# Kernel tuning notes

Hardware: AMD Instinct MI355X
Metric: run time of the kernel (lower is better)

## Reference

```python
"""Hybrid bidirectional encoder trunk (DEPTH layers) applied to two request groups with shared weights.

Inputs:
  x_prompt (BATCH, SEQ, D_MODEL), x_sample (DEC_BATCH, DEC_SEQ, D_MODEL)
  p_prompt (DEPTH, BATCH, SEQ, PLE_DIM), p_sample (DEPTH, DEC_BATCH, DEC_SEQ, PLE_DIM)
  weights stacked over a leading DEPTH axis.
Outputs: (y_prompt (BATCH, SEQ, D_MODEL), y_sample (DEC_BATCH, DEC_SEQ, D_MODEL)).

Each layer: one combined input projection -> three parallel token mixers
(FNet 2-D DFT, multi-scale centred pooling, Conformer conv module), each
multiplied by its own SiLU gate path, projected to D_MODEL, merged by per-channel
sigmoid gates, one output projection, DeepNorm post-LN residual, then a
Gemma-3n style gated per-layer input embedding added to the residual.
"""
import jax, jax.numpy as jnp
from jax import lax
import numpy as np

D_MODEL = 2048
BATCH = 8
SEQ = 2048
DEPTH = 4
DEC_BATCH = 2
DEC_SEQ = 8192

PLE_DIM = 256
FNET_GROUPS = 4
FNET_WIDTH = D_MODEL // 4
FNET_GROUP_DIM = FNET_WIDTH // FNET_GROUPS
POOL_WINDOWS = (2, 4, 8, 16)
POOL_GROUPS = len(POOL_WINDOWS)
POOL_WIDTH = D_MODEL // 2
POOL_GROUP_DIM = POOL_WIDTH // POOL_GROUPS
CONV_WIDTH = D_MODEL // 4
CONV_KERNEL = 31
N_BRANCHES = 3
IN_SPLITS = (FNET_WIDTH, FNET_WIDTH,
             POOL_WIDTH, POOL_WIDTH,
             2 * CONV_WIDTH, CONV_WIDTH,
             N_BRANCHES * D_MODEL)
N_IN = sum(IN_SPLITS)
IN_OFFSETS = tuple(int(o) for o in np.cumsum(IN_SPLITS)[:-1])
DEEPNORM_ALPHA = (2.0 * DEPTH) ** 0.25
DEEPNORM_BETA = (8.0 * DEPTH) ** -0.25
LN_EPS = 1e-5


def layer_norm(x, g, b):
    x32 = x.astype(jnp.float32)
    mu = jnp.mean(x32, axis=-1, keepdims=True)
    var = jnp.mean(jnp.square(x32 - mu), axis=-1, keepdims=True)
    y = (x32 - mu) * lax.rsqrt(var + LN_EPS) * g.astype(jnp.float32) + b.astype(jnp.float32)
    return y.astype(x.dtype)


def fourier_mix(u):
    bsz, s, _ = u.shape
    ug = u.reshape(bsz, s, FNET_GROUPS, FNET_GROUP_DIM).astype(jnp.float32)
    f = jnp.fft.fftn(ug, axes=(1, 3), norm="ortho").real
    return f.reshape(bsz, s, FNET_WIDTH).astype(u.dtype)


def pool_mix(u, w_grp, b_grp, scale):
    bsz, s, _ = u.shape
    ug = u.reshape(bsz, s, POOL_GROUPS, POOL_GROUP_DIM).astype(jnp.float32)
    csum = jnp.pad(lax.cumsum(ug, axis=1), ((0, 0), (1, 0), (0, 0), (0, 0)))
    t = jnp.arange(s)
    outs = []
    for gi, w in enumerate(POOL_WINDOWS):
        lo = jnp.clip(t - w // 2, 0, s)
        hi = jnp.clip(t - w // 2 + w, 0, s)
        c = csum[:, :, gi]
        win_sum = jnp.take(c, hi, axis=1) - jnp.take(c, lo, axis=1)
        cnt = (hi - lo).astype(jnp.float32)[None, :, None]
        outs.append(win_sum / cnt - ug[:, :, gi])
    pooled = jnp.stack(outs, axis=2)
    mixed = jnp.einsum('bsgc,gcd->bsgd', pooled, w_grp.astype(jnp.float32)) + b_grp.astype(jnp.float32)
    return (mixed.reshape(bsz, s, POOL_WIDTH) * scale.astype(jnp.float32)).astype(u.dtype)


def conv_module(glu_in, w_dw, b_dw, g, b):
    a, gate = jnp.split(glu_in, 2, axis=-1)
    v = a * jax.nn.sigmoid(gate)
    v = lax.conv_general_dilated(
        v, w_dw[:, None, :].astype(v.dtype), window_strides=(1,),
        padding=((CONV_KERNEL // 2, CONV_KERNEL // 2),),
        dimension_numbers=('NWC', 'WIO', 'NWC'),
        feature_group_count=CONV_WIDTH) + b_dw
    v = layer_norm(v, g, b)
    return jax.nn.silu(v)


def encoder_layer(x, p_i, w_in, b_in, w_fnet_proj, w_pool_group, b_pool_group, pool_scale,
                  w_pool_proj, w_dw, b_dw, conv_ln_g, conv_ln_b, w_conv_proj, w_out, b_out,
                  ln_g, ln_b, w_ple, w_ple_gate, b_ple_gate):
    h = jnp.einsum('bsd,dn->bsn', x, w_in) + b_in
    fv, fz, pv, pz, cglu, cz, mg = jnp.split(h, IN_OFFSETS, axis=-1)
    ya = jnp.einsum('bsc,cd->bsd', fourier_mix(fv) * jax.nn.silu(fz), w_fnet_proj)
    yb = jnp.einsum('bsc,cd->bsd', pool_mix(pv, w_pool_group, b_pool_group, pool_scale) * jax.nn.silu(pz), w_pool_proj)
    yc = jnp.einsum('bsc,cd->bsd', conv_module(cglu, w_dw, b_dw, conv_ln_g, conv_ln_b) * jax.nn.silu(cz), w_conv_proj)
    ga, gb, gc = jnp.split(jax.nn.sigmoid(mg), N_BRANCHES, axis=-1)
    merged = ga * ya + gb * yb + gc * yc
    out = jnp.einsum('bsd,de->bse', merged, w_out) + b_out
    x = layer_norm(DEEPNORM_ALPHA * x + out, ln_g, ln_b)
    ple = jnp.einsum('bsp,pd->bsd', p_i, w_ple)
    gate = jax.nn.sigmoid(jnp.einsum('bsd,de->bse', x, w_ple_gate) + b_ple_gate)
    return x + gate * ple


def trunk(x, p, emb_ln_g, emb_ln_b, w_in, b_in, w_fnet_proj, w_pool_group, b_pool_group,
          pool_scale, w_pool_proj, w_dw, b_dw, conv_ln_g, conv_ln_b, w_conv_proj, w_out, b_out,
          ln_g, ln_b, w_ple, w_ple_gate, b_ple_gate):
    x = layer_norm(x, emb_ln_g, emb_ln_b)
    for i in range(DEPTH):
        x = encoder_layer(x, p[i], w_in[i], b_in[i], w_fnet_proj[i], w_pool_group[i], b_pool_group[i],
                          pool_scale[i], w_pool_proj[i], w_dw[i], b_dw[i], conv_ln_g[i], conv_ln_b[i],
                          w_conv_proj[i], w_out[i], b_out[i], ln_g[i], ln_b[i], w_ple[i],
                          w_ple_gate[i], b_ple_gate[i])
    return x


def setup_inputs(seed: int = 0) -> dict:
    key = jax.random.key(seed)
    ks = jax.random.split(key, 26)
    f32 = jnp.float32
    nrm = lambda k, shape, s: (jax.random.normal(k, shape, f32) * s).astype(f32)
    return {
        "x_prompt": nrm(ks[0], (BATCH, SEQ, D_MODEL), 1.0),
        "x_sample": nrm(ks[1], (DEC_BATCH, DEC_SEQ, D_MODEL), 1.0),
        "p_prompt": nrm(ks[2], (DEPTH, BATCH, SEQ, PLE_DIM), 1.0),
        "p_sample": nrm(ks[3], (DEPTH, DEC_BATCH, DEC_SEQ, PLE_DIM), 1.0),
        "emb_ln_g": 1.0 + nrm(ks[4], (D_MODEL,), 0.02),
        "emb_ln_b": nrm(ks[5], (D_MODEL,), 0.02),
        "w_in": nrm(ks[6], (DEPTH, D_MODEL, N_IN), D_MODEL ** -0.5),
        "b_in": nrm(ks[7], (DEPTH, N_IN), 0.02),
        "w_fnet_proj": nrm(ks[8], (DEPTH, FNET_WIDTH, D_MODEL), DEEPNORM_BETA * FNET_WIDTH ** -0.5),
        "w_pool_group": nrm(ks[9], (DEPTH, POOL_GROUPS, POOL_GROUP_DIM, POOL_GROUP_DIM), POOL_GROUP_DIM ** -0.5),
        "b_pool_group": nrm(ks[10], (DEPTH, POOL_GROUPS, POOL_GROUP_DIM), 0.02),
        "pool_scale": 1.0 + nrm(ks[11], (DEPTH, POOL_WIDTH), 0.1),
        "w_pool_proj": nrm(ks[12], (DEPTH, POOL_WIDTH, D_MODEL), DEEPNORM_BETA * POOL_WIDTH ** -0.5),
        "w_dw": nrm(ks[13], (DEPTH, CONV_KERNEL, CONV_WIDTH), CONV_KERNEL ** -0.5),
        "b_dw": nrm(ks[14], (DEPTH, CONV_WIDTH), 0.02),
        "conv_ln_g": 1.0 + nrm(ks[15], (DEPTH, CONV_WIDTH), 0.02),
        "conv_ln_b": nrm(ks[16], (DEPTH, CONV_WIDTH), 0.02),
        "w_conv_proj": nrm(ks[17], (DEPTH, CONV_WIDTH, D_MODEL), DEEPNORM_BETA * CONV_WIDTH ** -0.5),
        "w_out": nrm(ks[18], (DEPTH, D_MODEL, D_MODEL), DEEPNORM_BETA * D_MODEL ** -0.5),
        "b_out": nrm(ks[19], (DEPTH, D_MODEL), 0.02),
        "ln_g": 1.0 + nrm(ks[20], (DEPTH, D_MODEL), 0.02),
        "ln_b": nrm(ks[21], (DEPTH, D_MODEL), 0.02),
        "w_ple": nrm(ks[22], (DEPTH, PLE_DIM, D_MODEL), 0.5 * PLE_DIM ** -0.5),
        "w_ple_gate": nrm(ks[23], (DEPTH, D_MODEL, D_MODEL), D_MODEL ** -0.5),
        "b_ple_gate": nrm(ks[24], (DEPTH, D_MODEL), 0.02),
    }


def reference(x_prompt, x_sample, p_prompt, p_sample, emb_ln_g, emb_ln_b, w_in, b_in, w_fnet_proj,
              w_pool_group, b_pool_group, pool_scale, w_pool_proj, w_dw, b_dw, conv_ln_g, conv_ln_b,
              w_conv_proj, w_out, b_out, ln_g, ln_b, w_ple, w_ple_gate, b_ple_gate):
    y_prompt = trunk(x_prompt, p_prompt, emb_ln_g, emb_ln_b, w_in, b_in, w_fnet_proj, w_pool_group,
                     b_pool_group, pool_scale, w_pool_proj, w_dw, b_dw, conv_ln_g, conv_ln_b,
                     w_conv_proj, w_out, b_out, ln_g, ln_b, w_ple, w_ple_gate, b_ple_gate)
    y_sample = trunk(x_sample, p_sample, emb_ln_g, emb_ln_b, w_in, b_in, w_fnet_proj, w_pool_group,
                     b_pool_group, pool_scale, w_pool_proj, w_dw, b_dw, conv_ln_g, conv_ln_b,
                     w_conv_proj, w_out, b_out, ln_g, ln_b, w_ple, w_ple_gate, b_ple_gate)
    return (y_prompt, y_sample)
```

## Files before the change

### kernel.hip

```cpp
#include <hip/hip_runtime.h>
#include <hip/hip_cooperative_groups.h>
#include <cstdio>
namespace cg = cooperative_groups;

#define LAS __attribute__((address_space(3)))
typedef unsigned short bf16_t;
typedef short bf16x8 __attribute__((ext_vector_type(8)));
typedef float f32x4 __attribute__((ext_vector_type(4)));
typedef float f32x2 __attribute__((ext_vector_type(2)));
typedef unsigned u32x4 __attribute__((ext_vector_type(4)));
typedef unsigned u32x2 __attribute__((ext_vector_type(2)));

constexpr int M_TOK = 32768, M_PROMPT = 16384, DM = 2048, NIN = 10752, LDH = 10240, DEPTH = 4, PLE = 256;
constexpr size_t SEG_F = 0, SEG_P = SEG_F + (size_t)M_TOK * 1024, SEG_C = SEG_P + (size_t)M_TOK * 2048, SEG_G = SEG_C + (size_t)M_TOK * 1024;
constexpr int LDF = 1024, LDP = 2048, LDC = 1024, LDG = 2048;
constexpr float LN_EPS = 1e-5f;
constexpr float DN_ALPHA = 1.6817928305074290f;
constexpr size_t WT_IN = 0, WT_F = (size_t)NIN * DM, WT_P = WT_F + (size_t)DM * 512, WT_C = WT_P + (size_t)DM * 1024, WT_OUT = WT_C + (size_t)DM * 512,
                 WT_PG = WT_OUT + (size_t)DM * DM, WT_PLE = WT_PG + (size_t)DM * DM, WT_LAYER = WT_PLE + (size_t)DM * PLE;
constexpr size_t OFF_WT = 0;
constexpr size_t OFF_FC = OFF_WT + (size_t)DEPTH * WT_LAYER * 2;
constexpr size_t OFF_BIAS = OFF_FC + (size_t)512 * 1024 * 2;
constexpr size_t OFF_H = OFF_BIAS + (size_t)DEPTH * NIN * 4;
constexpr size_t OFF_MRG = OFF_H + (size_t)M_TOK * LDH * 2;
constexpr size_t OFF_XB = OFF_MRG + (size_t)M_TOK * DM * 2;
constexpr size_t OFF_XC = OFF_XB + (size_t)M_TOK * DM * 2;
constexpr size_t OFF_PB = OFF_XC + (size_t)M_TOK * 1024 * 2;
constexpr size_t WS_END = OFF_PB + (size_t)M_TOK * PLE * 2;
constexpr size_t OFF_BAR = WS_END;
constexpr size_t OFF_CGB = OFF_BAR + 16384;
constexpr size_t OFF_STATS = OFF_CGB + (size_t)DEPTH * 2 * DM * 4;
constexpr size_t WS_END2 = OFF_STATS + (size_t)M_TOK * 2 * 4;
constexpr size_t OFF_PVF = OFF_H;
constexpr size_t OFF_XN = OFF_H;
constexpr size_t OFF_PLEB = OFF_H + (size_t)M_TOK * DM * 2;
static_assert(OFF_FC % 256 == 0 && OFF_BIAS % 256 == 0 && OFF_H % 256 == 0 && OFF_MRG % 256 == 0 && OFF_XB % 256 == 0 && OFF_XC % 256 == 0 && OFF_PB % 256 == 0, "align");

constexpr int LDS_BYTES = 131072 + 4096;
#ifndef PHM
#define PHM 0xFFFF
#endif

typedef __bf16 bf16x2_t __attribute__((ext_vector_type(2)));
__device__ __forceinline__ unsigned cvt_pk_bf16(float lo, float hi) { f32x2 v = {lo, hi}; bf16x2_t b = __builtin_convertvector(v, bf16x2_t); return __builtin_bit_cast(unsigned, b); }
__device__ __forceinline__ float bf_lo(unsigned w) { return __uint_as_float(w << 16); }
__device__ __forceinline__ float bf_hi(unsigned w) { return __uint_as_float(w & 0xffff0000u); }
__device__ __forceinline__ float bf1(bf16_t h) { return __uint_as_float(((unsigned)h) << 16); }
// ... 46 lines not shown
#define PG8_SA(b, h) (((b) * 2 + (h)) * HTB)
#define PG8_SB(b, h) ((4 + (b) * 2 + (h)) * HTB)
#define PG8_STAGE(bufoff, gbase, voff) do { _Pragma("unroll") for (int _i = 0; _i < 2; ++_i) \
        __builtin_amdgcn_global_load_lds((const unsigned*)((const char*)(gbase) + (voff)[_i]), (LAS unsigned*)(lds + (bufoff) + ldsw + _i * 8192), 16, 0, 0); } while (0)
#define PG8_LDA(dst, b, h) do { _Pragma("unroll") for (int m = 0; m < 4; ++m) _Pragma("unroll") for (int k = 0; k < 2; ++k) dst[m][k] = *(const LAS bf16x8*)(lds + PG8_SA(b, h) + aoff + m * 2048 + k * 1024); } while (0)
#define PG8_LDB(dst, b, h) do { _Pragma("unroll") for (int n = 0; n < 2; ++n) _Pragma("unroll") for (int k = 0; k < 2; ++k) dst[n][k] = *(const LAS bf16x8*)(lds + PG8_SB(b, h) + boff + n * 2048 + k * 1024); } while (0)
#define PG8_MMA(ai, bj, At, Bt) do { __builtin_amdgcn_s_setprio(1); _Pragma("unroll") for (int m = 0; m < 4; ++m) _Pragma("unroll") for (int n = 0; n < 2; ++n) _Pragma("unroll") for (int k = 0; k < 2; ++k) \
        acc[ai][bj][m][n] = __builtin_amdgcn_mfma_f32_16x16x32_bf16(Bt[n][k], At[m][k], acc[ai][bj][m][n], 0, 0, 0); __builtin_amdgcn_s_setprio(0); } while (0)
#define PG8_WAIT_V(n) asm volatile("s_waitcnt vmcnt(" #n ")" ::: "memory")
#define PG8_WAIT_L(n) asm volatile("s_waitcnt lgkmcnt(" #n ")" ::: "memory")
#define PG8_BAR __builtin_amdgcn_s_barrier()
#define PG8_SCHED __builtin_amdgcn_sched_barrier(0)
    Unit cur, nxt; int ui = 0;
    if (!S.next(0, cur)) return;
    f32x4 acc[2][2][4][2];
#pragma unroll
    for (int a = 0; a < 2; ++a)
#pragma unroll
        for (int b = 0; b < 2; ++b)
#pragma unroll
            for (int m = 0; m < 4; ++m)
#pragma unroll
                for (int n = 0; n < 2; ++n) acc[a][b][m][n] = (f32x4){0.f, 0.f, 0.f, 0.f};
    bf16x8 At[4][2], B0[2][2], B1[2][2];
    const char* cA = (const char*)g.A + (size_t)cur.pm * tstepA; const char* cB = (const char*)g.Bt + (size_t)cur.pn * tstepB;
    PG8_STAGE(PG8_SB(0, 0), cB, voffB); PG8_STAGE(PG8_SA(0, 0), cA, voffA); PG8_STAGE(PG8_SB(0, 1), cB + hstepB, voffB); PG8_STAGE(PG8_SA(0, 1), cA + hstepA, voffA);
    if (wr == 1) PG8_BAR;
    PG8_WAIT_V(4); PG8_BAR;
    PG8_STAGE(PG8_SB(1, 0), cB + kstep, voffB); PG8_STAGE(PG8_SA(1, 0), cA + kstep, voffA); PG8_STAGE(PG8_SB(1, 1), cB + hstepB + kstep, voffB);
    PG8_WAIT_V(6); PG8_BAR;
    for (;;) {
        const bool has_next = S.next(ui + 1, nxt);
        const char* nA = has_next ? (const char*)g.A + (size_t)nxt.pm * tstepA : cA; const char* nB = has_next ? (const char*)g.Bt + (size_t)nxt.pn * tstepB : cB;
        for (int t = 0; t < nt; t += 2) {
            const bool last = (t == nt - 2);
            const char* a1 = cA + (size_t)(t + 1) * kstep;
            const char* a2 = last ? nA : cA + (size_t)(t + 2) * kstep; const char* b2 = last ? nB : cB + (size_t)(t + 2) * kstep;
            const char* a3 = a2 + kstep; const char* b3 = b2 + kstep;
// ... 4 lines not shown
            PG8_LDA(At, 0, 1); PG8_STAGE(PG8_SA(0, 0), a2, voffA);
            PG8_BAR; PG8_WAIT_L(0); PG8_MMA(1, 0, At, B0); PG8_BAR; PG8_SCHED;
            PG8_STAGE(PG8_SB(0, 1), b2 + hstepB, voffB);
            PG8_WAIT_V(6); PG8_BAR; PG8_MMA(1, 1, At, B1); PG8_BAR;
            PG8_LDB(B0, 1, 0); PG8_SCHED; PG8_LDA(At, 1, 0); PG8_STAGE(PG8_SA(0, 1), a2 + hstepA, voffA);
            PG8_WAIT_L(8); PG8_BAR; PG8_WAIT_L(0); PG8_MMA(0, 0, At, B0); PG8_BAR; PG8_SCHED;
            PG8_LDB(B1, 1, 1); PG8_STAGE(PG8_SB(1, 0), b3, voffB);
            PG8_BAR; PG8_WAIT_L(0); PG8_MMA(0, 1, At, B1); PG8_BAR;
            PG8_LDA(At, 1, 1); PG8_STAGE(PG8_SA(1, 0), a3, voffA);
            PG8_BAR; PG8_WAIT_L(0); PG8_MMA(1, 0, At, B0); PG8_BAR; PG8_SCHED;
            PG8_STAGE(PG8_SB(1, 1), b3 + hstepB, voffB);
            PG8_WAIT_V(6); PG8_BAR; PG8_MMA(1, 1, At, B1); PG8_BAR;
        }
        E(acc, cur, wr, wc, fr, fq);
        if (!has_next) break;
#pragma unroll
        for (int a = 0; a < 2; ++a)
#pragma unroll
            for (int b = 0; b < 2; ++b)
#pragma unroll
                for (int m = 0; m < 4; ++m)
#pragma unroll
                    for (int n = 0; n < 2; ++n) acc[a][b][m][n] = (f32x4){0.f, 0.f, 0.f, 0.f};
        cur = nxt; cA = nA; cB = nB; ++ui;
    }
    PG8_WAIT_V(0);
    if (wr == 0) PG8_BAR;
    PG8_BAR;
#undef PG8_SA
#undef PG8_SB
#undef PG8_STAGE
#undef PG8_LDA
#undef PG8_LDB
#undef PG8_MMA
#undef PG8_WAIT_V
#undef PG8_WAIT_L
#undef PG8_BAR
#undef PG8_SCHED
}
}
using pg8::Unit;

typedef const f32x4 (&AccRef)[2][2][4][2];

struct EpiIn {
    bf16_t* H; const float* bias;
    template <int MODE> __device__ __forceinline__ void body(AccRef acc, const f32x4 (&bv)[2][2], int row0, size_t hc, int ld) const {
#pragma unroll
        for (int ai = 0; ai < 2; ++ai)
#pragma unroll
            for (int m = 0; m < 4; ++m) { bf16_t* rowp = H + (size_t)(row0 + ai * 128 + m * 16) * ld + hc;
#pragma unroll
                for (int bj = 0; bj < 2; ++bj) { f32x4 v0 = acc[ai][bj][m][0] + bv[bj][0], v1 = acc[ai][bj][m][1] + bv[bj][1];
                    if (MODE == 1) { v0 = silu4(v0); v1 = silu4(v1); }
                    if (MODE == 2) { v0 = sig4(v0); v1 = sig4(v1); }
                    *(u32x4*)(rowp + bj * 128) = pack8(v0, v1); } }
    }
    __device__ __forceinline__ void operator()(AccRef acc, const Unit& u, int wr, int wc, int fr, int fq) const {
        const int pn = u.pn; int mode, ld; size_t hc;
        if (pn < 2) { mode = 0; hc = SEG_F + pn * 256; ld = LDF; } else if (pn < 4) { mode = 1; hc = SEG_F + pn * 256; ld = LDF; }
        else if (pn < 8) { mode = 0; hc = SEG_P + (pn - 4) * 256; ld = LDP; } else if (pn < 12) { mode = 1; hc = SEG_P + (pn - 4) * 256; ld = LDP; }
        else if (pn < 16) { mode = 3; hc = SEG_C + (pn - 12) * 128; ld = LDC; } else if (pn < 18) { mode = 1; hc = SEG_C + 512 + (pn - 16) * 256; ld = LDC; }
        else { const int e = (pn - 18) * 256; mode = 2; hc = SEG_G + (size_t)(e >> 11) * M_TOK * LDG + (e & 2047); ld = LDG; }
        const int row0 = u.pm * 256 + wr * 64 + fr, lc = wc * 32 + 8 * fq;
        f32x4 bv[2][2];
#pragma unroll
        for (int bj = 0; bj < 2; ++bj)
#pragma unroll
            for (int n = 0; n < 2; ++n) bv[bj][n] = *(const f32x4*)(bias + pn * 256 + bj * 128 + lc + 4 * n);
        hc += lc;
        if (mode == 3) {
#pragma unroll
            for (int ai = 0; ai < 2; ++ai)
#pragma unroll
                for (int m = 0; m < 4; ++m) { bf16_t* rowp = H + (size_t)(row0 + ai * 128 + m * 16) * ld + hc;
                    const f32x4 a0 = acc[ai][0][m][0] + bv[0][0], a1 = acc[ai][0][m][1] + bv[0][1], g0 = acc[ai][1][m][0] + bv[1][0], g1 = acc[ai][1][m][1] + bv[1][1];
                    *(u32x4*)rowp = pack8(a0 * sig4(g0), a1 * sig4(g1)); }
        } else if (mode == 0) body<0>(acc, bv, row0, hc, ld);
        else if (mode == 1) body<1>(acc, bv, row0, hc, ld);
        else body<2>(acc, bv, row0, hc, ld);
    }
};
struct EpiFnet {
    bf16_t* H;
    __device__ __forceinline__ void operator()(AccRef acc, const Unit& u, int wr, int wc, int fr, int fq) const {
        const float sc = (u.pm < 64) ? 0.001953125f   : 0.0009765625f  ;
        const int row0 = u.pm * 256 + wr * 64 + fr, c0 = 512 + u.pn * 256 + wc * 32 + 8 * fq;
#pragma unroll
        for (int ai = 0; ai < 2; ++ai) {
            u32x4 zw[4][2];
#pragma unroll
            for (int m = 0; m < 4; ++m)
#pragma unroll
                for (int bj = 0; bj < 2; ++bj) zw[m][bj] = *(const u32x4*)(H + SEG_F + (size_t)(row0 + ai * 128 + m * 16) * LDF + c0 + bj * 128);
#pragma unroll
            for (int m = 0; m < 4; ++m) { bf16_t* rowp = H + SEG_F + (size_t)(row0 + ai * 128 + m * 16) * LDF + c0;
#pragma unroll
                for (int bj = 0; bj < 2; ++bj) { f32x4 z0, z1; unpack8(zw[m][bj], z0, z1);
                    *(u32x4*)(rowp + bj * 128) = pack8(acc[ai][bj][m][0] * sc * z0, acc[ai][bj][m][1] * sc * z1); } }
            asm volatile("" ::: "memory");
        }
    }
};
template <bool FIRST> struct EpiMerge {
    bf16_t* MRG; const bf16_t* gate;
    __device__ __forceinline__ void operator()(AccRef acc, const Unit& u, int wr, int wc, int fr, int fq) const {
        const int row0 = u.pm * 256 + wr * 64 + fr, c0 = u.pn * 256 + wc * 32 + 8 * fq;
        constexpr int NB = FIRST ? 4 : 2;
#pragma unroll
        for (int ai = 0; ai < 2; ++ai)
#pragma unroll
        for (int mh = 0; mh < 4; mh += NB) {
            u32x4 gw[NB][2], pw[NB][2];
#pragma unroll
            for (int mm = 0; mm < NB; ++mm)
#pragma unroll
                for (int bj = 0; bj < 2; ++bj) { const size_t row = (size_t)(row0 + ai * 128 + (mh + mm) * 16);
                    gw[mm][bj] = *(const u32x4*)(gate + row * LDG + c0 + bj * 128);
                    if constexpr (FIRST) pw[mm][bj] = (u32x4){0u, 0u, 0u, 0u}; else pw[mm][bj] = *(const u32x4*)(MRG + row * DM + c0 + bj * 128); }
#pragma unroll
            for (int mm = 0; mm < NB; ++mm) { const int m = mh + mm; bf16_t* mp = MRG + (size_t)(row0 + ai * 128 + m * 16) * DM + c0;
#pragma unroll
                for (int bj = 0; bj < 2; ++bj) { f32x4 g0, g1, p0, p1; unpack8(gw[mm][bj], g0, g1); unpack8(pw[mm][bj], p0, p1);
                    *(u32x4*)(mp + bj * 128) = pack8(g0 * acc[ai][bj][m][0] + p0, g1 * acc[ai][bj][m][1] + p1); } }
            asm volatile("" ::: "memory");
        }
    }
};
struct EpiOut {
    float* X; const float* bias; const float* lng; bf16_t* YG; float* stats;
    __device__ __forceinline__ void operator()(AccRef acc, const Unit& u, int wr, int wc, int fr, int fq) const {
        const int row0 = u.pm * 256 + wr * 64 + fr, c0 = u.pn * 256 + wc * 32 + 8 * fq;
#pragma unroll
        for (int bj = 0; bj < 2; ++bj) {
            const f32x4 bv0 = *(const f32x4*)(bias + c0 + bj * 128), bv1 = *(const f32x4*)(bias + c0 + bj * 128 + 4), gv0 = *(const f32x4*)(lng + c0 + bj * 128), gv1 = *(const f32x4*)(lng + c0 + bj * 128 + 4);
#pragma unroll
            for (int ai = 0; ai < 2; ++ai)
#pragma unroll
            for (int mh = 0; mh < 4; mh += 2) {
                f32x4 xv[4][2];
#pragma unroll
                for (int m = mh; m < mh + 2; ++m)
#pragma unroll
                    for (int n = 0; n < 2; ++n) xv[m][n] = *(const f32x4*)(X + (size_t)(row0 + ai * 128 + m * 16) * DM + c0 + bj * 128 + 4 * n);
#pragma unroll
                for (int m = mh; m < mh + 2; ++m) { const int row = row0 + ai * 128 + m * 16; float* xp = X + (size_t)row * DM + c0 + bj * 128; bf16_t* yp = YG + (size_t)row * DM + c0 + bj * 128;
                    const f32x4 y0 = xv[m][0] * DN_ALPHA + acc[ai][bj][m][0] + bv0, y1 = xv[m][1] * DN_ALPHA + acc[ai][bj][m][1] + bv1;
                    *(f32x4*)xp = y0; *(f32x4*)(xp + 4) = y1;
                    *(u32x4*)yp = pack8(y0 * gv0, y1 * gv1);
                    float sm = (y0[0] + y0[1]) + (y0[2] + y0[3]) + (y1[0] + y1[1]) + (y1[2] + y1[3]);
                    float sq = (y0[0] * y0[0] + y0[1] * y0[1]) + (y0[2] * y0[2] + y0[3] * y0[3]) + (y1[0] * y1[0] + y1[1] * y1[1]) + (y1[2] * y1[2] + y1[3] * y1[3]);
                    sm += __shfl_xor(sm, 16); sq += __shfl_xor(sq, 16); sm += __shfl_xor(sm, 32); sq += __shfl_xor(sq, 32);
                    if (fq == 0) { (void)__hip_atomic_fetch_add(stats + 2 * row, sm, __ATOMIC_RELAXED, __HIP_MEMORY_SCOPE_AGENT); (void)__hip_atomic_fetch_add(stats + 2 * row + 1, sq, __ATOMIC_RELAXED, __HIP_MEMORY_SCOPE_AGENT); } }
                asm volatile("" ::: "memory");
            }
        }
    }
};
struct EpiPlain {
    bf16_t* O;
    __device__ __forceinline__ void operator()(AccRef acc, const Unit& u, int wr, int wc, int fr, int fq) const {
        const int row0 = u.pm * 256 + wr * 64 + fr, c0 = u.pn * 256 + wc * 32 + 8 * fq;
#pragma unroll
        for (int ai = 0; ai < 2; ++ai)
#pragma unroll
            for (int m = 0; m < 4; ++m) { bf16_t* op = O + (size_t)(row0 + ai * 128 + m * 16) * DM + c0;
#pragma unroll
                for (int bj = 0; bj < 2; ++bj) *(u32x4*)(op + bj * 128) = pack8(acc[ai][bj][m][0], acc[ai][bj][m][1]); }
    }
};
struct EpiGate {
    float* X; const float* cg; const float* cb; const float* lng; const float* lnb; const bf16_t* PLEB; bf16_t* XB; const float* stats;
    __device__ __forceinline__ void operator()(AccRef acc, const Unit& u, int wr, int wc, int fr, int fq) const {
        const int row0 = u.pm * 256 + wr * 64 + fr, c0 = u.pn * 256 + wc * 32 + 8 * fq;
#pragma unroll
        for (int bj = 0; bj < 2; ++bj) {
            const f32x4 g0 = *(const f32x4*)(lng + c0 + bj * 128), g1 = *(const f32x4*)(lng + c0 + bj * 128 + 4), b0 = *(const f32x4*)(lnb + c0 + bj * 128), b1 = *(const f32x4*)(lnb + c0 + bj * 128 + 4);
            const f32x4 cg0 = *(const f32x4*)(cg + c0 + bj * 128), cg1 = *(const f32x4*)(cg + c0 + bj * 128 + 4), cb0 = *(const f32x4*)(cb + c0 + bj * 128), cb1 = *(const f32x4*)(cb + c0 + bj * 128 + 4);
#pragma unroll
            for (int ai = 0; ai < 2; ++ai)
#pragma unroll
            for (int mh = 0; mh < 4; mh += 2) {
                u32x4 pw[4]; f32x4 yv[4][2]; f32x2 st[4];
#pragma unroll
                for (int m = mh; m < mh + 2; ++m) { const int row = row0 + ai * 128 + m * 16; const size_t ro = (size_t)row * DM + c0 + bj * 128;
                    pw[m] = *(const u32x4*)(PLEB + ro); yv[m][0] = *(const f32x4*)(X + ro); yv[m][1] = *(const f32x4*)(X + ro + 4); st[m] = *(const f32x2*)(stats + 2 * row); }
#pragma unroll
// ... 32 lines not shown
__device__ __forceinline__ void transpose_item(const float* W, int ldw, int col0, bf16_t* WT, int ldt, int row0, int k0, LAS float* scr, int lane) {
    { float wv[32];
#pragma unroll
    for (int i = 0; i < 32; ++i) { const int kk = 2 * i + (lane >> 5); wv[i] = W[(size_t)(k0 + kk) * ldw + col0 + (lane & 31)]; }
#pragma unroll
    for (int i = 0; i < 32; ++i) { const int kk = 2 * i + (lane >> 5); scr[kk * 33 + (lane & 31)] = wv[i]; } }
    LDS_WAIT();
    const int c = lane & 7;
#pragma unroll
    for (int j = 0; j < 4; ++j) { const int n = (lane >> 3) + 8 * j; const LAS float* s = scr + (8 * c) * 33 + n;
        u32x4 o; o.x = cvt_pk_bf16(s[0 * 33], s[1 * 33]); o.y = cvt_pk_bf16(s[2 * 33], s[3 * 33]); o.z = cvt_pk_bf16(s[4 * 33], s[5 * 33]); o.w = cvt_pk_bf16(s[6 * 33], s[7 * 33]);
        *(u32x4*)(WT + (size_t)(row0 + n) * ldt + k0 + 8 * c) = o; }
    LDS_WAIT();
}

__device__ __forceinline__ void fft_lds(LAS f32x2* X, const LAS f32x2* tw, int logR, int logCW, int tid) {
    const int CWm = (1 << logCW) - 1;
    for (int p = 0; p < logR; ++p) {
        const int lh = logR - 1 - p, half = 1 << lh;
#pragma unroll 4
        for (int it = 0; it < 16; ++it) {
            const int f = it * 512 + tid, c = f & CWm, j = f >> logCW, grp = j >> lh, pos = j & (half - 1);
            const int i0 = ((grp << (lh + 1)) + pos), i1 = i0 + half;
            const f32x2 a = X[(i0 << logCW) + c], b = X[(i1 << logCW) + c], w = tw[pos << p];
            const f32x2 d = a - b;
            X[(i0 << logCW) + c] = a + b;
            X[(i1 << logCW) + c] = (f32x2){d.x * w.x - d.y * w.y, d.x * w.y + d.y * w.x};
        }
        __syncthreads();
    }
// ... 24 lines not shown
    unsigned sum, cnt, mine, sp = 0u;
    for (;;) {
        sum = 0u; cnt = 0u; mine = 0u;
#pragma unroll
        for (unsigned j = 0; j < 16; ++j) { const unsigned c = xb_ld(&bar[XB_XCNT(j)]); sum += c; cnt += (c > 0u) ? 1u : 0u; mine = (j == x) ? c : mine; }
        if (sum == G) break;
        __builtin_amdgcn_s_sleep(1);
        if ((++sp & 255u) == 0u) { if (xb_ld(&bar[XB_TMO])) break; if (sp > XB_SPIN_CAP) { atomicAdd(&bar[XB_TMO], 1u); break; } }
    }
    nloc = mine > 0u ? mine : 1u; nx = cnt > 0u ? cnt : 1u;
}
__device__ __forceinline__ void xcd_barrier(const XcdBarrier& b) {
    asm volatile("s_waitcnt vmcnt(0)" ::: "memory");
    __syncthreads();
    if (threadIdx.x == 0) {
        unsigned* bar = b.bar;
        __builtin_amdgcn_s_waitcnt(0);
        unsigned nloc = b.st[0], nx = b.st[1];
        if (nloc == 0u) { xcd_barrier_complete(bar, b.x, nloc, nx); b.st[0] = nloc; b.st[1] = nx; }
        const unsigned old = xb_add(&bar[XB_XSUB(b.x)], 1u);
        const unsigned gen = old / nloc;
        if (old + 1u == (gen + 1u) * nloc) {
            __builtin_amdgcn_fence(__ATOMIC_RELEASE, "agent");
            asm volatile("s_waitcnt vmcnt(0)" ::: "memory");
            const unsigned og = xb_add(&bar[XB_TOP], 1u);
            const unsigned tg = og / nx;
            if (og + 1u == (tg + 1u) * nx) xb_add(&bar[XB_TOPGEN], 1u);
            else XB_SPIN(xb_ld(&bar[XB_TOPGEN]) == tg, bar);
            __builtin_amdgcn_fence(__ATOMIC_ACQUIRE, "agent");
            xb_add(&bar[XB_XGEN(b.x)], 1u);
            asm volatile("s_waitcnt vmcnt(0)" ::: "memory");
        } else {
            XB_SPIN(xb_ld(&bar[XB_XGEN(b.x)]) == gen, bar);
            __builtin_amdgcn_fence(__ATOMIC_ACQUIRE, "agent");
            asm volatile("s_waitcnt vmcnt(0)" ::: "memory");
        }
    }
    __syncthreads();
}

typedef const __attribute__((address_space(4))) Params* KP;
__device__ __forceinline__ KP kparams() { unsigned long long k = (unsigned long long)__builtin_amdgcn_kernarg_segment_ptr(); asm volatile("" : "+s"(k)); return (KP)k; }
#define KARGS0 KP p = kparams(); unsigned char* ws = p->ws; \
    bf16_t* WT = (bf16_t*)(ws + OFF_WT); bf16_t* FC = (bf16_t*)(ws + OFF_FC); float* BIASP = (float*)(ws + OFF_BIAS); \
    bf16_t* H = (bf16_t*)(ws + OFF_H); bf16_t* MRG = (bf16_t*)(ws + OFF_MRG); bf16_t* XB = (bf16_t*)(ws + OFF_XB); f32x2* ZB = (f32x2*)(ws + OFF_XB); \
    bf16_t* XC = (bf16_t*)(ws + OFF_XC); bf16_t* PB = (bf16_t*)(ws + OFF_PB); float* PVF = (float*)(ws + OFF_PVF); \
    bf16_t* XN = (bf16_t*)(ws + OFF_XN); bf16_t* PLEB = (bf16_t*)(ws + OFF_PLEB); float* X = p->out; \
    float* CGB = (float*)(ws + OFF_CGB); float* STATS = (float*)(ws + OFF_STATS); \
    (void)WT; (void)FC; (void)BIASP; (void)H; (void)MRG; (void)XB; (void)ZB; (void)XC; (void)PB; (void)PVF; (void)XN; (void)PLEB; (void)X; (void)CGB; (void)STATS;
#define KARGS KARGS0 const bf16_t* wt = WT + (size_t)l * WT_LAYER; (void)wt;
__global__ void __launch_bounds__(512, 2) fwd_megakernel(Params p_) {
    extern __shared__ __attribute__((aligned(16))) unsigned char smem[];
    cg::grid_group grid = cg::this_grid();
    LAS unsigned char* lds = (LAS unsigned char*)smem;
    const int G = gridDim.x, bid = blockIdx.x;
    const int NGW = G * 8;
    const size_t NGT = (size_t)G * 512;
    volatile LAS unsigned* xst = (volatile LAS unsigned*)(lds + 131072 + 4000);
    if (threadIdx.x < 2) xst[threadIdx.x] = 0u;
    __syncthreads();
    const XcdBarrier xbar = xcd_barrier_post((unsigned*)(kparams()->ws + OFF_BAR), xst);

    if (PHM & 1)
// ... 22 lines not shown
        }
        for (size_t e = gt; e < (size_t)512 * 1024; e += NGT) {
            const int r = (int)(e >> 10), q = (int)(e & 1023), g = r >> 7, d = r & 127, half = q >> 9, g2 = (q >> 7) & 3, c = q & 127;
            float v = 0.f;
            if (g == g2) { const float ang = (float)((c * d) & 127) * (1.0f / 64.0f); v = half ? sinpif(ang) : cospif(ang); }
            FC[e] = (bf16_t)(cvt_pk_bf16(v, 0.f) & 0xffffu);
        }
        for (size_t e = gt; e < (size_t)DEPTH * DM * 16; e += NGT) {
            const int kc = (int)(e / ((size_t)DEPTH * DM)), le = (int)(e % ((size_t)DEPTH * DM)), l = le / DM, col = le % DM;
            const float* w = p->in[I_WPG] + ((size_t)l * DM + kc * 128) * DM + col; const float* g = p->in[I_LNG] + l * DM + kc * 128; const float* b = p->in[I_LNB] + l * DM + kc * 128;
            float sg = 0.f, sb = (kc == 0) ? p->in[I_BPG][l * DM + col] : 0.f;
#pragma unroll 8
            for (int k = 0; k < 128; ++k) { const float wv = w[(size_t)k * DM]; sg += g[k] * wv; sb += b[k] * wv; }
            (void)__hip_atomic_fetch_add(CGB + ((size_t)l * 2 + 0) * DM + col, sg, __ATOMIC_RELAXED, __HIP_MEMORY_SCOPE_AGENT);
            (void)__hip_atomic_fetch_add(CGB + ((size_t)l * 2 + 1) * DM + col, sb, __ATOMIC_RELAXED, __HIP_MEMORY_SCOPE_AGENT);
        }
        for (int row = gw; row < M_TOK; row += NGW) {
            const float* src = row < M_PROMPT ? p->in[I_XP] + (size_t)row * DM : p->in[I_XS] + (size_t)(row - M_PROMPT) * DM;
            ln_row(src, X + (size_t)row * DM, XB + (size_t)row * DM, p->in[I_EG], p->in[I_EB], lane);
        }
    }
    CG_SYNC();
    if (PHM & 2)
    {
        TID_VARS
            KARGS0
        LAS float* scr = (LAS float*)(lds + wave * 16384);
        constexpr int IT_IN = 32 * 336, IT_F = 8 * 64, IT_P = 16 * 64, IT_C = 8 * 64, IT_OUT = 32 * 64, IT_PG = 32 * 64, IT_PLE = 4 * 64;
        constexpr int IT_LAYER = IT_IN + IT_F + IT_P + IT_C + IT_OUT + IT_PG + IT_PLE;
        for (int it = gw; it < DEPTH * IT_LAYER; it += NGW) {
// ... 27 lines not shown

    for (int l = 0; l < DEPTH; ++l) {
        if (PHM & 4)
        {
            TID_VARS
            KARGS
            pg8::Gemm g{XB, wt + WT_IN, M_TOK, NIN, DM, DM, DM}; pg8::StaticOrder S; S.init(M_TOK, NIN, G, bid);
            EpiIn E{H, BIASP + (size_t)l * NIN};
            pg8::gemm_phase(lds, g, S, E, tid);
        }
        GRID_SYNC();
        if (PHM & 8)
        {
            TID_VARS
            KARGS
            if (tid < 16) { const float ang = (float)tid * (1.0f / 16.0f); TW[tid] = (f32x2){cospif(ang), -sinpif(ang)}; }
            for (int t = bid; t < 1024; t += G) {
                int base, n1, S1, lS;
                if (t < 512) { base = (t >> 6) * 2048; n1 = t & 63; S1 = 64; lS = 11; } else { const int tt = t - 512; base = M_PROMPT + (tt >> 8) * 8192; n1 = tt & 255; S1 = 256; lS = 13; }
                __syncthreads();
                if (tid < 32) { const int k2 = (int)(__brev((unsigned)tid) >> 27); const float ang = (float)((k2 * n1) & ((1 << lS) - 1)) * (2.0f / (float)(1 << lS)); TW2[tid] = (f32x2){cospif(ang), -sinpif(ang)}; }
                { bf16_t hv[32];
#pragma unroll
                for (int n2 = 0; n2 < 32; ++n2) hv[n2] = H[SEG_F + (size_t)(base + n1 + S1 * n2) * LDF + tid];
#pragma unroll
                for (int n2 = 0; n2 < 32; ++n2) FX[n2 * 512 + tid] = (f32x2){bf1(hv[n2]), 0.f}; }
                __syncthreads();
                fft_lds(FX, TW, 5, 9, tid);
#pragma unroll 8
                for (int i2 = 0; i2 < 32; ++i2) { const int k2 = (int)(__brev((unsigned)i2) >> 27); const f32x2 z = FX[i2 * 512 + tid], w = TW2[i2];
                    ZB[(size_t)(base + k2 * S1 + n1) * 512 + tid] = (f32x2){z.x * w.x - z.y * w.y, z.x * w.y + z.y * w.x}; }
            }
            __syncthreads();
            {
                LAS float* WD = (LAS float*)lds;
                LAS unsigned char* VT = lds + 63488;
                const float* wdw = p->in[I_WDW] + (size_t)l * 31 * 512;
                for (int e = tid; e < 31 * 512; e += 512) WD[e] = wdw[e];
                const float* bdw = p->in[I_BDW] + l * 512 + 8 * lane; const float* cg_ = p->in[I_CG] + l * 512 + 8 * lane; const float* cb_ = p->in[I_CB] + l * 512 + 8 * lane;
                const f32x4 bd0 = *(const f32x4*)bdw, bd1 = *(const f32x4*)(bdw + 4), lg0 = *(const f32x4*)cg_, lg1 = *(const f32x4*)(cg_ + 4), lb0 = *(const f32x4*)cb_, lb1 = *(const f32x4*)(cb_ + 4);
                for (int rb = bid; rb < M_TOK / 128; rb += G)
                for (int c = 0; c < 4; ++c) {
                    const int R0 = rb * 128 + 32 * c; int base, S; seq_of_row(R0, base, S); const int t0 = R0 - base;
                    __syncthreads();
#pragma unroll
                    for (int it = 0; it < 8; ++it) { const int idx = it * 512 + tid; if (idx < 62 * 64) { const int q = idx >> 6, c16 = idx & 63, tt = t0 - 15 + q;
// ... 59 lines not shown
                    *(u32x4*)(PB + o) = pack8(*(const f32x4*)src, *(const f32x4*)(src + 4));
                }
            }
        }
        GRID_SYNC();
        if (PHM & 16)
        {
            TID_VARS
            KARGS
            for (int t = bid; t < 1024; t += G) {
                int base, k2, cc, lR, lCW;
                if (t < 512) { base = (t >> 6) * 2048; const int rem = t & 63; k2 = rem >> 1; cc = rem & 1; lR = 6; lCW = 8; }
                else { const int tt = t - 512; base = M_PROMPT + (tt >> 8) * 8192; const int rem = tt & 255; k2 = rem >> 3; cc = rem & 7; lR = 8; lCW = 6; }
                const int R = 1 << lR, CWm = (1 << lCW) - 1;
                __syncthreads();
                if (tid < (R >> 1)) { const float ang = (float)tid * (2.0f / (float)R); TW[tid] = (f32x2){cospif(ang), -sinpif(ang)}; }
                const f32x2* zsrc = ZB + (size_t)(base + k2 * R) * 512 + (cc << lCW);
#pragma unroll
                for (int ih = 0; ih < 32; ih += 16) { f32x2 zv[16];
#pragma unroll
                    for (int it = 0; it < 16; ++it) { const int f = (ih + it) * 512 + tid, c = f & CWm, n1 = f >> lCW; zv[it] = zsrc[(size_t)n1 * 512 + c]; }
#pragma unroll
                    for (int it = 0; it < 16; ++it) FX[(ih + it) * 512 + tid] = zv[it]; }
                __syncthreads();
                fft_lds(FX, TW, lR, lCW, tid);
#pragma unroll 8
                for (int it = 0; it < 32; ++it) { const int f = it * 512 + tid, c = f & CWm, i1 = f >> lCW; const int k1 = (int)(__brev((unsigned)i1) >> (32 - lR));
                    const f32x2 z = FX[f]; bf16_t* o = XC + (size_t)(base + k2 + 32 * k1) * 1024 + (cc << lCW) + c;
                    o[0] = (bf16_t)(cvt_pk_bf16(z.x, 0.f) & 0xffffu); o[512] = (bf16_t)(cvt_pk_bf16(z.y, 0.f) & 0xffffu); }
            }
            __syncthreads();
// ... 66 lines not shown
```

Before: 11.63 ms.

## Fold bias into accumulator init, precompute FFT twiddles, register-resident 32-point FFT

The GEMM accumulators are now initialised through a per-epilogue init hook, so input and output projection biases are preloaded into the accumulators and the epilogue no longer adds them. FFT twiddle factors are computed once in the setup phase into a workspace table and copied from there, replacing per-tile cospif/sinpif calls. The first 32-point FFT pass now runs entirely in registers with constant twiddles instead of staging through LDS. The change also widens the EpiOut row loop, forces NB=4 in EpiMerge, and pins barrier variables in scalar registers. This adds register pressure and a small workspace table in exchange for fewer transcendental calls and less LDS traffic.

Measured after the change: 11.52 ms. About the same (-0.9%).

```diff
diff --git a/kernel.hip b/kernel.hip
--- a/kernel.hip
+++ b/kernel.hip
@@ -30,7 +30,9 @@
 constexpr size_t OFF_BAR = WS_END;
 constexpr size_t OFF_CGB = OFF_BAR + 16384;
 constexpr size_t OFF_STATS = OFF_CGB + (size_t)DEPTH * 2 * DM * 4;
-constexpr size_t WS_END2 = OFF_STATS + (size_t)M_TOK * 2 * 4;
+constexpr size_t OFF_TWT = OFF_STATS + (size_t)M_TOK * 2 * 4;
+constexpr int TW_2A = 0, TW_2B = 64 * 32, TW_RA = TW_2B + 256 * 32, TW_RB = TW_RA + 32, TW_RC = TW_RB + 128, TW_N = TW_RC + 16;
+constexpr size_t WS_END2 = OFF_TWT + (size_t)TW_N * 8;
 constexpr size_t OFF_PVF = OFF_H;
 constexpr size_t OFF_XN = OFF_H;
 constexpr size_t OFF_PLEB = OFF_H + (size_t)M_TOK * DM * 2;
@@ -107,14 +109,7 @@
     Unit cur, nxt; int ui = 0;
     if (!S.next(0, cur)) return;
     f32x4 acc[2][2][4][2];
-#pragma unroll
-    for (int a = 0; a < 2; ++a)
-#pragma unroll
-        for (int b = 0; b < 2; ++b)
-#pragma unroll
-            for (int m = 0; m < 4; ++m)
-#pragma unroll
-                for (int n = 0; n < 2; ++n) acc[a][b][m][n] = (f32x4){0.f, 0.f, 0.f, 0.f};
+    E.init(acc, cur, wr, wc, fr, fq);
     bf16x8 At[4][2], B0[2][2], B1[2][2];
     const char* cA = (const char*)g.A + (size_t)cur.pm * tstepA; const char* cB = (const char*)g.Bt + (size_t)cur.pn * tstepB;
     PG8_STAGE(PG8_SB(0, 0), cB, voffB); PG8_STAGE(PG8_SA(0, 0), cA, voffA); PG8_STAGE(PG8_SB(0, 1), cB + hstepB, voffB); PG8_STAGE(PG8_SA(0, 1), cA + hstepA, voffA);
@@ -149,14 +144,7 @@
         }
         E(acc, cur, wr, wc, fr, fq);
         if (!has_next) break;
-#pragma unroll
-        for (int a = 0; a < 2; ++a)
-#pragma unroll
-            for (int b = 0; b < 2; ++b)
-#pragma unroll
-                for (int m = 0; m < 4; ++m)
-#pragma unroll
-                    for (int n = 0; n < 2; ++n) acc[a][b][m][n] = (f32x4){0.f, 0.f, 0.f, 0.f};
+        E.init(acc, nxt, wr, wc, fr, fq);
         cur = nxt; cA = nA; cB = nB; ++ui;
     }
     PG8_WAIT_V(0);
@@ -178,15 +166,37 @@
 
 typedef const f32x4 (&AccRef)[2][2][4][2];
 
+typedef f32x4 (&AccMut)[2][2][4][2];
+__device__ __forceinline__ void acc_zero(AccMut acc) {
+#pragma unroll
+    for (int a = 0; a < 2; ++a)
+#pragma unroll
+        for (int b = 0; b < 2; ++b)
+#pragma unroll
+            for (int m = 0; m < 4; ++m)
+#pragma unroll
+                for (int n = 0; n < 2; ++n) acc[a][b][m][n] = (f32x4){0.f, 0.f, 0.f, 0.f};
+}
+__device__ __forceinline__ void acc_bias(AccMut acc, const float* bcol  ) {
+#pragma unroll
+    for (int b = 0; b < 2; ++b)
+#pragma unroll
+        for (int n = 0; n < 2; ++n) { const f32x4 bv = *(const f32x4*)(bcol + b * 128 + 4 * n);
+#pragma unroll
+            for (int a = 0; a < 2; ++a)
+#pragma unroll
+                for (int m = 0; m < 4; ++m) acc[a][b][m][n] = bv; }
+}
 struct EpiIn {
     bf16_t* H; const float* bias;
-    template <int MODE> __device__ __forceinline__ void body(AccRef acc, const f32x4 (&bv)[2][2], int row0, size_t hc, int ld) const {
+    __device__ __forceinline__ void init(AccMut acc, const Unit& u, int wr, int wc, int fr, int fq) const { acc_bias(acc, bias + u.pn * 256 + wc * 32 + 8 * fq); }
+    template <int MODE> __device__ __forceinline__ void body(AccRef acc, int row0, size_t hc, int ld) const {
 #pragma unroll
         for (int ai = 0; ai < 2; ++ai)
 #pragma unroll
             for (int m = 0; m < 4; ++m) { bf16_t* rowp = H + (size_t)(row0 + ai * 128 + m * 16) * ld + hc;
 #pragma unroll
-                for (int bj = 0; bj < 2; ++bj) { f32x4 v0 = acc[ai][bj][m][0] + bv[bj][0], v1 = acc[ai][bj][m][1] + bv[bj][1];
+                for (int bj = 0; bj < 2; ++bj) { f32x4 v0 = acc[ai][bj][m][0], v1 = acc[ai][bj][m][1];
                     if (MODE == 1) { v0 = silu4(v0); v1 = silu4(v1); }
                     if (MODE == 2) { v0 = sig4(v0); v1 = sig4(v1); }
                     *(u32x4*)(rowp + bj * 128) = pack8(v0, v1); } }
@@ -198,26 +208,22 @@
         else if (pn < 16) { mode = 3; hc = SEG_C + (pn - 12) * 128; ld = LDC; } else if (pn < 18) { mode = 1; hc = SEG_C + 512 + (pn - 16) * 256; ld = LDC; }
         else { const int e = (pn - 18) * 256; mode = 2; hc = SEG_G + (size_t)(e >> 11) * M_TOK * LDG + (e & 2047); ld = LDG; }
         const int row0 = u.pm * 256 + wr * 64 + fr, lc = wc * 32 + 8 * fq;
-        f32x4 bv[2][2];
-#pragma unroll
-        for (int bj = 0; bj < 2; ++bj)
-#pragma unroll
-            for (int n = 0; n < 2; ++n) bv[bj][n] = *(const f32x4*)(bias + pn * 256 + bj * 128 + lc + 4 * n);
         hc += lc;
         if (mode == 3) {
 #pragma unroll
             for (int ai = 0; ai < 2; ++ai)
 #pragma unroll
                 for (int m = 0; m < 4; ++m) { bf16_t* rowp = H + (size_t)(row0 + ai * 128 + m * 16) * ld + hc;
-                    const f32x4 a0 = acc[ai][0][m][0] + bv[0][0], a1 = acc[ai][0][m][1] + bv[0][1], g0 = acc[ai][1][m][0] + bv[1][0], g1 = acc[ai][1][m][1] + bv[1][1];
+                    const f32x4 a0 = acc[ai][0][m][0], a1 = acc[ai][0][m][1], g0 = acc[ai][1][m][0], g1 = acc[ai][1][m][1];
                     *(u32x4*)rowp = pack8(a0 * sig4(g0), a1 * sig4(g1)); }
-        } else if (mode == 0) body<0>(acc, bv, row0, hc, ld);
-        else if (mode == 1) body<1>(acc, bv, row0, hc, ld);
-        else body<2>(acc, bv, row0, hc, ld);
+        } else if (mode == 0) body<0>(acc, row0, hc, ld);
+        else if (mode == 1) body<1>(acc, row0, hc, ld);
+        else body<2>(acc, row0, hc, ld);
     }
 };
 struct EpiFnet {
     bf16_t* H;
+    __device__ __forceinline__ void init(AccMut acc, const Unit&, int, int, int, int) const { acc_zero(acc); }
     __device__ __forceinline__ void operator()(AccRef acc, const Unit& u, int wr, int wc, int fr, int fq) const {
         const float sc = (u.pm < 64) ? 0.001953125f   : 0.0009765625f  ;
         const int row0 = u.pm * 256 + wr * 64 + fr, c0 = 512 + u.pn * 256 + wc * 32 + 8 * fq;
@@ -239,9 +245,10 @@
 };
 template <bool FIRST> struct EpiMerge {
     bf16_t* MRG; const bf16_t* gate;
+    __device__ __forceinline__ void init(AccMut acc, const Unit&, int, int, int, int) const { acc_zero(acc); }
     __device__ __forceinline__ void operator()(AccRef acc, const Unit& u, int wr, int wc, int fr, int fq) const {
         const int row0 = u.pm * 256 + wr * 64 + fr, c0 = u.pn * 256 + wc * 32 + 8 * fq;
-        constexpr int NB = FIRST ? 4 : 2;
+        constexpr int NB = 4;
 #pragma unroll
         for (int ai = 0; ai < 2; ++ai)
 #pragma unroll
@@ -264,23 +271,24 @@
 };
 struct EpiOut {
     float* X; const float* bias; const float* lng; bf16_t* YG; float* stats;
+    __device__ __forceinline__ void init(AccMut acc, const Unit& u, int wr, int wc, int fr, int fq) const { acc_bias(acc, bias + u.pn * 256 + wc * 32 + 8 * fq); }
     __device__ __forceinline__ void operator()(AccRef acc, const Unit& u, int wr, int wc, int fr, int fq) const {
         const int row0 = u.pm * 256 + wr * 64 + fr, c0 = u.pn * 256 + wc * 32 + 8 * fq;
 #pragma unroll
         for (int bj = 0; bj < 2; ++bj) {
-            const f32x4 bv0 = *(const f32x4*)(bias + c0 + bj * 128), bv1 = *(const f32x4*)(bias + c0 + bj * 128 + 4), gv0 = *(const f32x4*)(lng + c0 + bj * 128), gv1 = *(const f32x4*)(lng + c0 + bj * 128 + 4);
+            const f32x4 gv0 = *(const f32x4*)(lng + c0 + bj * 128), gv1 = *(const f32x4*)(lng + c0 + bj * 128 + 4);
 #pragma unroll
             for (int ai = 0; ai < 2; ++ai)
 #pragma unroll
-            for (int mh = 0; mh < 4; mh += 2) {
+            for (int mh = 0; mh < 4; mh += 4) {
                 f32x4 xv[4][2];
 #pragma unroll
-                for (int m = mh; m < mh + 2; ++m)
+                for (int m = mh; m < mh + 4; ++m)
 #pragma unroll
                     for (int n = 0; n < 2; ++n) xv[m][n] = *(const f32x4*)(X + (size_t)(row0 + ai * 128 + m * 16) * DM + c0 + bj * 128 + 4 * n);
 #pragma unroll
-                for (int m = mh; m < mh + 2; ++m) { const int row = row0 + ai * 128 + m * 16; float* xp = X + (size_t)row * DM + c0 + bj * 128; bf16_t* yp = YG + (size_t)row * DM + c0 + bj * 128;
-                    const f32x4 y0 = xv[m][0] * DN_ALPHA + acc[ai][bj][m][0] + bv0, y1 = xv[m][1] * DN_ALPHA + acc[ai][bj][m][1] + bv1;
+                for (int m = mh; m < mh + 4; ++m) { const int row = row0 + ai * 128 + m * 16; float* xp = X + (size_t)row * DM + c0 + bj * 128; bf16_t* yp = YG + (size_t)row * DM + c0 + bj * 128;
+                    const f32x4 y0 = xv[m][0] * DN_ALPHA + acc[ai][bj][m][0], y1 = xv[m][1] * DN_ALPHA + acc[ai][bj][m][1];
                     *(f32x4*)xp = y0; *(f32x4*)(xp + 4) = y1;
                     *(u32x4*)yp = pack8(y0 * gv0, y1 * gv1);
                     float sm = (y0[0] + y0[1]) + (y0[2] + y0[3]) + (y1[0] + y1[1]) + (y1[2] + y1[3]);
@@ -294,6 +302,7 @@
 };
 struct EpiPlain {
     bf16_t* O;
+    __device__ __forceinline__ void init(AccMut acc, const Unit&, int, int, int, int) const { acc_zero(acc); }
     __device__ __forceinline__ void operator()(AccRef acc, const Unit& u, int wr, int wc, int fr, int fq) const {
         const int row0 = u.pm * 256 + wr * 64 + fr, c0 = u.pn * 256 + wc * 32 + 8 * fq;
 #pragma unroll
@@ -306,6 +315,7 @@
 };
 struct EpiGate {
     float* X; const float* cg; const float* cb; const float* lng; const float* lnb; const bf16_t* PLEB; bf16_t* XB; const float* stats;
+    __device__ __forceinline__ void init(AccMut acc, const Unit&, int, int, int, int) const { acc_zero(acc); }
     __device__ __forceinline__ void operator()(AccRef acc, const Unit& u, int wr, int wc, int fr, int fq) const {
         const int row0 = u.pm * 256 + wr * 64 + fr, c0 = u.pn * 256 + wc * 32 + 8 * fq;
 #pragma unroll
@@ -368,6 +378,8 @@
     LDS_WAIT();
 }
 
+constexpr float C32[16] = {1.000000000e+00f, 9.807852804e-01f, 9.238795325e-01f, 8.314696123e-01f, 7.071067812e-01f, 5.555702330e-01f, 3.826834324e-01f, 1.950903220e-01f, 6.123233996e-17f, -1.950903220e-01f, -3.826834324e-01f, -5.555702330e-01f, -7.071067812e-01f, -8.314696123e-01f, -9.238795325e-01f, -9.807852804e-01f};
+constexpr float S32[16] = {0.000000000e+00f, 1.950903220e-01f, 3.826834324e-01f, 5.555702330e-01f, 7.071067812e-01f, 8.314696123e-01f, 9.238795325e-01f, 9.807852804e-01f, 1.000000000e+00f, 9.807852804e-01f, 9.238795325e-01f, 8.314696123e-01f, 7.071067812e-01f, 5.555702330e-01f, 3.826834324e-01f, 1.950903220e-01f};
 __device__ __forceinline__ void fft_lds(LAS f32x2* X, const LAS f32x2* tw, int logR, int logCW, int tid) {
     const int CWm = (1 << logCW) - 1;
     for (int p = 0; p < logR; ++p) {
@@ -422,11 +434,13 @@
     asm volatile("s_waitcnt vmcnt(0)" ::: "memory");
     __syncthreads();
     if (threadIdx.x == 0) {
-        unsigned* bar = b.bar;
+        unsigned long long bar_ = (unsigned long long)b.bar; unsigned bx = b.x;
+        asm volatile("" : "+s"(bar_), "+s"(bx));
+        unsigned* bar = (unsigned*)bar_;
         __builtin_amdgcn_s_waitcnt(0);
         unsigned nloc = b.st[0], nx = b.st[1];
-        if (nloc == 0u) { xcd_barrier_complete(bar, b.x, nloc, nx); b.st[0] = nloc; b.st[1] = nx; }
-        const unsigned old = xb_add(&bar[XB_XSUB(b.x)], 1u);
+        if (nloc == 0u) { xcd_barrier_complete(bar, bx, nloc, nx); b.st[0] = nloc; b.st[1] = nx; }
+        const unsigned old = xb_add(&bar[XB_XSUB(bx)], 1u);
         const unsigned gen = old / nloc;
         if (old + 1u == (gen + 1u) * nloc) {
             __builtin_amdgcn_fence(__ATOMIC_RELEASE, "agent");
@@ -436,10 +450,10 @@
             if (og + 1u == (tg + 1u) * nx) xb_add(&bar[XB_TOPGEN], 1u);
             else XB_SPIN(xb_ld(&bar[XB_TOPGEN]) == tg, bar);
             __builtin_amdgcn_fence(__ATOMIC_ACQUIRE, "agent");
-            xb_add(&bar[XB_XGEN(b.x)], 1u);
+            xb_add(&bar[XB_XGEN(bx)], 1u);
             asm volatile("s_waitcnt vmcnt(0)" ::: "memory");
         } else {
-            XB_SPIN(xb_ld(&bar[XB_XGEN(b.x)]) == gen, bar);
+            XB_SPIN(xb_ld(&bar[XB_XGEN(bx)]) == gen, bar);
             __builtin_amdgcn_fence(__ATOMIC_ACQUIRE, "agent");
             asm volatile("s_waitcnt vmcnt(0)" ::: "memory");
         }
@@ -454,7 +468,7 @@
     bf16_t* H = (bf16_t*)(ws + OFF_H); bf16_t* MRG = (bf16_t*)(ws + OFF_MRG); bf16_t* XB = (bf16_t*)(ws + OFF_XB); f32x2* ZB = (f32x2*)(ws + OFF_XB); \
     bf16_t* XC = (bf16_t*)(ws + OFF_XC); bf16_t* PB = (bf16_t*)(ws + OFF_PB); float* PVF = (float*)(ws + OFF_PVF); \
     bf16_t* XN = (bf16_t*)(ws + OFF_XN); bf16_t* PLEB = (bf16_t*)(ws + OFF_PLEB); float* X = p->out; \
-    float* CGB = (float*)(ws + OFF_CGB); float* STATS = (float*)(ws + OFF_STATS); \
+    float* CGB = (float*)(ws + OFF_CGB); float* STATS = (float*)(ws + OFF_STATS); f32x2* TWT = (f32x2*)(ws + OFF_TWT); (void)TWT; \
     (void)WT; (void)FC; (void)BIASP; (void)H; (void)MRG; (void)XB; (void)ZB; (void)XC; (void)PB; (void)PVF; (void)XN; (void)PLEB; (void)X; (void)CGB; (void)STATS;
 #define KARGS KARGS0 const bf16_t* wt = WT + (size_t)l * WT_LAYER; (void)wt;
 __global__ void __launch_bounds__(512, 2) fwd_megakernel(Params p_) {
@@ -507,6 +521,15 @@
             for (int k = 0; k < 128; ++k) { const float wv = w[(size_t)k * DM]; sg += g[k] * wv; sb += b[k] * wv; }
             (void)__hip_atomic_fetch_add(CGB + ((size_t)l * 2 + 0) * DM + col, sg, __ATOMIC_RELAXED, __HIP_MEMORY_SCOPE_AGENT);
             (void)__hip_atomic_fetch_add(CGB + ((size_t)l * 2 + 1) * DM + col, sb, __ATOMIC_RELAXED, __HIP_MEMORY_SCOPE_AGENT);
+        }
+        for (size_t e = gt; e < (size_t)TW_N; e += NGT) {
+            float ang;
+            if (e < (size_t)TW_RA) { const int big = e >= (size_t)TW_2B, ee = (int)e - (big ? TW_2B : 0), n1 = ee >> 5, i2 = ee & 31, k2 = (int)(__brev((unsigned)i2) >> 27), lS = big ? 13 : 11;
+                ang = (float)((k2 * n1) & ((1 << lS) - 1)) * (2.0f / (float)(1 << lS)); }
+            else if (e < (size_t)TW_RB) ang = (float)(e - TW_RA) * (2.0f / 64.f);
+            else if (e < (size_t)TW_RC) ang = (float)(e - TW_RB) * (2.0f / 256.f);
+            else ang = (float)(e - TW_RC) * (2.0f / 32.f);
+            TWT[e] = (f32x2){cospif(ang), -sinpif(ang)};
         }
         for (int row = gw; row < M_TOK; row += NGW) {
             const float* src = row < M_PROMPT ? p->in[I_XP] + (size_t)row * DM : p->in[I_XS] + (size_t)(row - M_PROMPT) * DM;
@@ -564,22 +587,32 @@
         {
             TID_VARS
             KARGS
-            if (tid < 16) { const float ang = (float)tid * (1.0f / 16.0f); TW[tid] = (f32x2){cospif(ang), -sinpif(ang)}; }
+            if (tid < 16) TW[tid] = TWT[TW_RC + tid];
             for (int t = bid; t < 1024; t += G) {
                 int base, n1, S1, lS;
                 if (t < 512) { base = (t >> 6) * 2048; n1 = t & 63; S1 = 64; lS = 11; } else { const int tt = t - 512; base = M_PROMPT + (tt >> 8) * 8192; n1 = tt & 255; S1 = 256; lS = 13; }
                 __syncthreads();
-                if (tid < 32) { const int k2 = (int)(__brev((unsigned)tid) >> 27); const float ang = (float)((k2 * n1) & ((1 << lS) - 1)) * (2.0f / (float)(1 << lS)); TW2[tid] = (f32x2){cospif(ang), -sinpif(ang)}; }
+                if (tid < 32) TW2[tid] = TWT[(t < 512 ? TW_2A : TW_2B) + n1 * 32 + tid];
                 { bf16_t hv[32];
 #pragma unroll
                 for (int n2 = 0; n2 < 32; ++n2) hv[n2] = H[SEG_F + (size_t)(base + n1 + S1 * n2) * LDF + tid];
-#pragma unroll
-                for (int n2 = 0; n2 < 32; ++n2) FX[n2 * 512 + tid] = (f32x2){bf1(hv[n2]), 0.f}; }
                 __syncthreads();
-                fft_lds(FX, TW, 5, 9, tid);
-#pragma unroll 8
-                for (int i2 = 0; i2 < 32; ++i2) { const int k2 = (int)(__brev((unsigned)i2) >> 27); const f32x2 z = FX[i2 * 512 + tid], w = TW2[i2];
-                    ZB[(size_t)(base + k2 * S1 + n1) * 512 + tid] = (f32x2){z.x * w.x - z.y * w.y, z.x * w.y + z.y * w.x}; }
+                float re[32], im[32];
+#pragma unroll
+                for (int n2 = 0; n2 < 32; ++n2) { re[n2] = bf1(hv[n2]); im[n2] = 0.f; }
+#pragma unroll
+                for (int ps = 0; ps < 5; ++ps) {
+#pragma unroll
+                    for (int j = 0; j < 16; ++j) {
+                        const int half = 16 >> ps, grp = j >> (4 - ps), pos = j & (half - 1), i0 = (grp << (5 - ps)) + pos, i1 = i0 + half, m = pos << ps;
+                        const float ar = re[i0], ai = im[i0], br = re[i1], bi = im[i1], dr = ar - br, di = ai - bi;
+                        re[i0] = ar + br; im[i0] = ai + bi;
+                        re[i1] = dr * C32[m] + di * S32[m]; im[i1] = di * C32[m] - dr * S32[m];
+                    }
+                }
+#pragma unroll
+                for (int i2 = 0; i2 < 32; ++i2) { const int k2 = ((i2 & 1) << 4) | ((i2 & 2) << 2) | (i2 & 4) | ((i2 & 8) >> 2) | ((i2 & 16) >> 4); const f32x2 w = TW2[i2];
+                    ZB[(size_t)(base + k2 * S1 + n1) * 512 + tid] = (f32x2){re[i2] * w.x - im[i2] * w.y, re[i2] * w.y + im[i2] * w.x}; } }
             }
             __syncthreads();
             {
@@ -669,7 +702,7 @@
                 else { const int tt = t - 512; base = M_PROMPT + (tt >> 8) * 8192; const int rem = tt & 255; k2 = rem >> 3; cc = rem & 7; lR = 8; lCW = 6; }
                 const int R = 1 << lR, CWm = (1 << lCW) - 1;
                 __syncthreads();
-                if (tid < (R >> 1)) { const float ang = (float)tid * (2.0f / (float)R); TW[tid] = (f32x2){cospif(ang), -sinpif(ang)}; }
+                if (tid < (R >> 1)) TW[tid] = TWT[(lR == 6 ? TW_RA : TW_RB) + tid];
                 const f32x2* zsrc = ZB + (size_t)(base + k2 * R) * 512 + (cc << lCW);
 #pragma unroll
                 for (int ih = 0; ih < 32; ih += 16) { f32x2 zv[16];
```
